# Kernel optimization log

Hardware: AMD Instinct MI355X
Metric: run time of the kernel (lower is better)

The kernel has to match this reference:

```python
import math
import jax, jax.numpy as jnp
from jax import lax

D_MODEL = 1024
BATCH = 16
SEQ = 4096
DEPTH = 2

GRID_W = 64
HEAD_DIM = D_MODEL // 16
GROUP_W = 4 * HEAD_DIM
MIX_WIDTH = 4 * GROUP_W
N_HEADS_A = 4
N_KV_A = 2
GQA_GROUP = N_HEADS_A // N_KV_A
N_HEADS_B = 4
MLA_Q_RANK = 3 * HEAD_DIM
MLA_KV_RANK = 2 * HEAD_DIM
MLA_NOPE = HEAD_DIM
MLA_ROPE = HEAD_DIM // 2
MLA_V = HEAD_DIM
N_HEADS_C = 4
DIFF_QK = HEAD_DIM // 2
DIFF_V = HEAD_DIM
N_HEADS_D = 4
NA_ROWS_MAX = 8
NA_COLS = 16
D_FF = 4 * D_MODEL
Q_BLOCK = 128
ROPE_BASE = 10000.0
EPS = 1e-6

A_COLS = (N_HEADS_A + 2 * N_KV_A) * HEAD_DIM
B_COLS = MLA_Q_RANK + MLA_KV_RANK + MLA_ROPE
C_COLS = 3 * GROUP_W
D_COLS = 3 * GROUP_W
IN_COLS = A_COLS + B_COLS + C_COLS + D_COLS
SPLITS = (A_COLS, A_COLS + B_COLS, A_COLS + B_COLS + C_COLS)


def rms_norm(x, g):
    xf = x.astype(jnp.float32)
    y = xf * lax.rsqrt(jnp.mean(xf * xf, axis=-1, keepdims=True) + EPS)
    return (y * g.astype(jnp.float32)).astype(x.dtype)


def rope_angles(pos, dim):
    inv = ROPE_BASE ** (-jnp.arange(0, dim, 2, dtype=jnp.float32) / dim)
    return pos.astype(jnp.float32)[:, None] * inv[None, :]


def apply_rope(x, ang):
    x1, x2 = jnp.split(x, 2, axis=-1)
    cos = jnp.cos(ang).astype(x.dtype)
    sin = jnp.sin(ang).astype(x.dtype)
    return jnp.concatenate([x1 * cos - x2 * sin, x1 * sin + x2 * cos], axis=-1)


def axial_rope(x, ang_row, ang_col):
    xr, xc = jnp.split(x, 2, axis=-1)
    return jnp.concatenate([apply_rope(xr, ang_row), apply_rope(xc, ang_col)], axis=-1)


def alibi_slopes(n_heads):
    return jnp.exp2(-8.0 * jnp.arange(1, n_heads + 1, dtype=jnp.float32) / n_heads)


def neighbourhood_index(n_tokens):
    rows = n_tokens // GRID_W
    kr = min(NA_ROWS_MAX, rows)
    kc = min(NA_COLS, GRID_W)
    t = jnp.arange(n_tokens, dtype=jnp.int32)
    r, c = t // GRID_W, t % GRID_W
    r0 = jnp.clip(r - kr // 2, 0, rows - kr)
    c0 = jnp.clip(c - kc // 2, 0, GRID_W - kc)
    key_r = r0[:, None, None] + jnp.arange(kr, dtype=jnp.int32)[None, :, None]
    key_c = c0[:, None, None] + jnp.arange(kc, dtype=jnp.int32)[None, None, :]
    idx = (key_r * GRID_W + key_c).reshape(n_tokens, kr * kc)
    dr = key_r - r[:, None, None] + (NA_ROWS_MAX - 1)
    dc = key_c - c[:, None, None] + (NA_COLS - 1)
    rel = (dr * (2 * NA_COLS - 1) + dc).reshape(n_tokens, kr * kc)
    return idx, rel


def sweep_query_blocks(block_fn, n_tokens):
    out = lax.map(block_fn, jnp.arange(n_tokens // Q_BLOCK))
    return jnp.moveaxis(out, 0, 1).reshape(out.shape[1], n_tokens, out.shape[-1])


def gqa_axial(u, q_gain, k_gain, ang_row, ang_col):
    b, s, _ = u.shape
    q, k, v = jnp.split(u, [N_HEADS_A * HEAD_DIM, (N_HEADS_A + N_KV_A) * HEAD_DIM], axis=-1)
    q = q.reshape(b, s, N_KV_A, GQA_GROUP, HEAD_DIM).transpose(0, 2, 3, 1, 4)
    k = k.reshape(b, s, N_KV_A, HEAD_DIM).transpose(0, 2, 1, 3)
    v = v.reshape(b, s, N_KV_A, HEAD_DIM).transpose(0, 2, 1, 3)
    q = axial_rope(rms_norm(q, q_gain), ang_row, ang_col)
    k = axial_rope(rms_norm(k, k_gain), ang_row, ang_col)
    scale = HEAD_DIM ** -0.5

    def block(i):
        qb = lax.dynamic_slice_in_dim(q, i * Q_BLOCK, Q_BLOCK, axis=3)
        sc = jnp.einsum('bkgqd,bksd->bkgqs', qb, k, preferred_element_type=jnp.float32) * scale
        p = jax.nn.softmax(sc, axis=-1).astype(v.dtype)
        o = jnp.einsum('bkgqs,bksd->bqkgd', p, v)
        return o.reshape(b, Q_BLOCK, N_HEADS_A * HEAD_DIM)

    return sweep_query_blocks(block, s)


def mla(u, cq_gain, ckv_gain, w_uq, w_ukv, ang_seq):
    b, s, _ = u.shape
    c_q, c_kv, k_rope = jnp.split(u, [MLA_Q_RANK, MLA_Q_RANK + MLA_KV_RANK], axis=-1)
    q = (rms_norm(c_q, cq_gain) @ w_uq).reshape(b, s, N_HEADS_B, MLA_NOPE + MLA_ROPE).transpose(0, 2, 1, 3)
    kv = (rms_norm(c_kv, ckv_gain) @ w_ukv).reshape(b, s, N_HEADS_B, MLA_NOPE + MLA_V).transpose(0, 2, 1, 3)
    q_nope, q_rope = jnp.split(q, [MLA_NOPE], axis=-1)
    k_nope, v = jnp.split(kv, [MLA_NOPE], axis=-1)
    q_rope = apply_rope(q_rope, ang_seq)
    k_rope = apply_rope(k_rope, ang_seq)
    scale = (MLA_NOPE + MLA_ROPE) ** -0.5

    def block(i):
        qn = lax.dynamic_slice_in_dim(q_nope, i * Q_BLOCK, Q_BLOCK, axis=2)
        qr = lax.dynamic_slice_in_dim(q_rope, i * Q_BLOCK, Q_BLOCK, axis=2)
        sc = (jnp.einsum('bhqd,bhsd->bhqs', qn, k_nope, preferred_element_type=jnp.float32)
              + jnp.einsum('bhqr,bsr->bhqs', qr, k_rope, preferred_element_type=jnp.float32)) * scale
        p = jax.nn.softmax(sc, axis=-1).astype(v.dtype)
        o = jnp.einsum('bhqs,bhsd->bqhd', p, v)
        return o.reshape(b, Q_BLOCK, N_HEADS_B * MLA_V)

    return sweep_query_blocks(block, s)


def diff_attention(u, lq1, lk1, lq2, lk2, g_head, slopes, lambda_init):
    b, s, _ = u.shape
    q, k, v = jnp.split(u, [GROUP_W, 2 * GROUP_W], axis=-1)
    q = q.reshape(b, s, N_HEADS_C, 2, DIFF_QK).transpose(0, 2, 3, 1, 4)
    k = k.reshape(b, s, N_HEADS_C, 2, DIFF_QK).transpose(0, 2, 3, 1, 4)
    v = v.reshape(b, s, N_HEADS_C, DIFF_V).transpose(0, 2, 1, 3)
    f32 = jnp.float32
    lam = (jnp.exp(jnp.sum(lq1.astype(f32) * lk1.astype(f32)))
           - jnp.exp(jnp.sum(lq2.astype(f32) * lk2.astype(f32))) + lambda_init)
    t = jnp.arange(s, dtype=jnp.int32)
    scale = DIFF_QK ** -0.5

    def block(i):
        qb = lax.dynamic_slice_in_dim(q, i * Q_BLOCK, Q_BLOCK, axis=3)
        qpos = i * Q_BLOCK + jnp.arange(Q_BLOCK, dtype=jnp.int32)
        dist = jnp.abs(qpos[:, None] - t[None, :]).astype(f32)
        bias = -slopes[:, None, None, None] * dist
        sc = jnp.einsum('bhmqd,bhmsd->bhmqs', qb, k, preferred_element_type=f32) * scale + bias
        p = jax.nn.softmax(sc, axis=-1)
        a = (p[:, :, 0] - lam * p[:, :, 1]).astype(v.dtype)
        o = jnp.einsum('bhqs,bhsd->bqhd', a, v)
        o = rms_norm(o, g_head) * (1.0 - lambda_init)
        return o.reshape(b, Q_BLOCK, N_HEADS_C * DIFF_V)

    return sweep_query_blocks(block, s)


def neighbourhood_attention(u, rel_bias, na_idx, na_rel):
    b, s, _ = u.shape
    q, k, v = jnp.split(u, [GROUP_W, 2 * GROUP_W], axis=-1)
    q = q.reshape(b, s, N_HEADS_D, HEAD_DIM)
    k = k.reshape(b, s, N_HEADS_D, HEAD_DIM)
    v = v.reshape(b, s, N_HEADS_D, HEAD_DIM)
    bias_flat = rel_bias.reshape(N_HEADS_D, -1).astype(jnp.float32)
    scale = HEAD_DIM ** -0.5

    def block(i):
        qb = lax.dynamic_slice_in_dim(q, i * Q_BLOCK, Q_BLOCK, axis=1)
        idx = lax.dynamic_slice_in_dim(na_idx, i * Q_BLOCK, Q_BLOCK, axis=0)
        rel = lax.dynamic_slice_in_dim(na_rel, i * Q_BLOCK, Q_BLOCK, axis=0)
        kb = jnp.take(k, idx, axis=1)
        vb = jnp.take(v, idx, axis=1)
        sc = (jnp.einsum('bqhd,bqnhd->bhqn', qb, kb, preferred_element_type=jnp.float32) * scale
              + jnp.take(bias_flat, rel, axis=1))
        p = jax.nn.softmax(sc, axis=-1).astype(v.dtype)
        o = jnp.einsum('bhqn,bqnhd->bqhd', p, vb)
        return o.reshape(b, Q_BLOCK, N_HEADS_D * HEAD_DIM)

    return sweep_query_blocks(block, s)


def setup_inputs(seed: int = 0) -> dict:
    key = jax.random.key(seed)
    ks = jax.random.split(key, 26)
    L = DEPTH

    def dense(k, fan_in, fan_out):
        return jax.random.normal(k, (L, fan_in, fan_out), jnp.float32) * fan_in ** -0.5

    def gain(k, dim):
        return 1.0 + 0.02 * jax.random.normal(k, (L, dim), jnp.float32)

    def small(k, shape, sc):
        return sc * jax.random.normal(k, shape, jnp.float32)

    return {
        'x': jax.random.normal(ks[0], (BATCH, SEQ, D_MODEL), jnp.float32),
        'norm_mix_pre': gain(ks[1], D_MODEL),
        'norm_mix_post': gain(ks[2], D_MODEL),
        'norm_mlp_pre': gain(ks[3], D_MODEL),
        'norm_mlp_post': gain(ks[4], D_MODEL),
        'w_in': dense(ks[5], D_MODEL, IN_COLS),
        'a_q_norm': gain(ks[6], HEAD_DIM),
        'a_k_norm': gain(ks[7], HEAD_DIM),
        'b_cq_norm': gain(ks[8], MLA_Q_RANK),
        'b_ckv_norm': gain(ks[9], MLA_KV_RANK),
        'b_w_uq': dense(ks[10], MLA_Q_RANK, N_HEADS_B * (MLA_NOPE + MLA_ROPE)),
        'b_w_ukv': dense(ks[11], MLA_KV_RANK, N_HEADS_B * (MLA_NOPE + MLA_V)),
        'c_lambda_q1': small(ks[12], (L, DIFF_QK), 0.1),
        'c_lambda_k1': small(ks[13], (L, DIFF_QK), 0.1),
        'c_lambda_q2': small(ks[14], (L, DIFF_QK), 0.1),
        'c_lambda_k2': small(ks[15], (L, DIFF_QK), 0.1),
        'd_rel_bias': small(ks[16], (L, N_HEADS_D, 2 * NA_ROWS_MAX - 1, 2 * NA_COLS - 1), 0.1),
        'g_out_a': gain(ks[17], GROUP_W),
        'g_out_b': gain(ks[18], GROUP_W),
        'g_out_c': gain(ks[19], DIFF_V),
        'g_out_d': gain(ks[20], GROUP_W),
        'w_out': dense(ks[21], MIX_WIDTH, D_MODEL),
        'w_up': dense(ks[22], D_MODEL, D_FF),
        'w_down': dense(ks[23], D_FF, D_MODEL),
    }


def reference(x, norm_mix_pre, norm_mix_post, norm_mlp_pre, norm_mlp_post, w_in,
              a_q_norm, a_k_norm, b_cq_norm, b_ckv_norm, b_w_uq, b_w_ukv,
              c_lambda_q1, c_lambda_k1, c_lambda_q2, c_lambda_k2, d_rel_bias,
              g_out_a, g_out_b, g_out_c, g_out_d, w_out, w_up, w_down):
    n_tokens = x.shape[1]
    t = jnp.arange(n_tokens, dtype=jnp.int32)
    ang_row = rope_angles(t // GRID_W, HEAD_DIM // 2)
    ang_col = rope_angles(t % GRID_W, HEAD_DIM // 2)
    ang_seq = rope_angles(t, MLA_ROPE)
    slopes = alibi_slopes(N_HEADS_C)
    na_idx, na_rel = neighbourhood_index(n_tokens)

    for l in range(DEPTH):
        h = rms_norm(x, norm_mix_pre[l])
        u = h @ w_in[l]
        ua, ub, uc, ud = jnp.split(u, SPLITS, axis=-1)
        oa = rms_norm(gqa_axial(ua, a_q_norm[l], a_k_norm[l], ang_row, ang_col), g_out_a[l])
        ob = rms_norm(mla(ub, b_cq_norm[l], b_ckv_norm[l], b_w_uq[l], b_w_ukv[l], ang_seq), g_out_b[l])
        lambda_init = 0.8 - 0.6 * math.exp(-0.3 * l)
        oc = diff_attention(uc, c_lambda_q1[l], c_lambda_k1[l], c_lambda_q2[l], c_lambda_k2[l],
                            g_out_c[l], slopes, lambda_init)
        od = rms_norm(neighbourhood_attention(ud, d_rel_bias[l], na_idx, na_rel), g_out_d[l])
        mix = jnp.concatenate([oa, ob, oc, od], axis=-1) @ w_out[l]
        x = x + rms_norm(mix, norm_mix_post[l])
        h = rms_norm(x, norm_mlp_pre[l])
        f = jnp.square(jax.nn.relu(h @ w_up[l])) @ w_down[l]
        x = x + rms_norm(f, norm_mlp_post[l])
    return x
```

## Files before the change

kernel.hip:

```cpp
#include <hip/hip_runtime.h>
#include <hip/hip_cooperative_groups.h>
#include <cstdio>
namespace cg = cooperative_groups;

#ifndef MK_ONE_LAUNCH
#define MK_ONE_LAUNCH 1
#endif

typedef unsigned short bf16_t;
typedef __attribute__((ext_vector_type(8))) short bf16x8;
typedef __attribute__((ext_vector_type(16))) float f32x16;
typedef __attribute__((ext_vector_type(2))) float f32x2;
typedef __attribute__((ext_vector_type(2))) __bf16 bf16x2_t;
#define DI __device__ __forceinline__
#define MFMA(a, b, c) __builtin_amdgcn_mfma_f32_32x32x16_bf16((a), (b), (c), 0, 0, 0)

constexpr int NT = 512;
constexpr int T_TOK = 65536;
constexpr int SEQ = 4096;
constexpr float EPS = 1e-6f;
constexpr float LOG2E = 1.4426950408889634f;
constexpr long SLOT_ELEMS = (long)T_TOK * 64;

constexpr size_t OFF_CTRL = 0;
// ... 446 lines not shown
    for (int tb = 0; tb < 2; ++tb) {
      const float* q = ssq + (size_t)(tok0 + tb * 32 + r) * 8;
      rs[tb] = frsq((q[0] + q[1] + q[2]) * (1.f / 192.f) + EPS) * (0.10206207261596575f * LOG2E);
    }
    epi_slot(acc, big + slot * SLOT_ELEMS, tok0, nullptr, (nt < 2) ? 0 : 2, tab, nullptr, rs);
  } else if (G == G_UKV) {
    const int slot = SL_BKN + nt * 2 + wn;
    float rs[2];
#pragma unroll
    for (int tb = 0; tb < 2; ++tb) {
      const float* q = ssq + (size_t)(tok0 + tb * 32 + r) * 8;
      rs[tb] = frsq((q[3] + q[4]) * (1.f / 128.f) + EPS);
    }
    epi_slot(acc, big + slot * SLOT_ELEMS, tok0, nullptr, 0, tab, nullptr, rs,
             (unsigned*)(p.ws + OFF_KMAX) + (layer * 16 + (tok0 >> 12)) * 32 + KM_BN + nt * 2 + wn);
  } else if (G == G_OUT || G == G_DOWN) {
    float* out = (float*)(p.ws + OFF_MIX);
#pragma unroll
    for (int tb = 0; tb < 2; ++tb)
#pragma unroll
      for (int nb = 0; nb < 2; ++nb)
#pragma unroll
        for (int g = 0; g < 4; ++g) {
          float4 v = make_float4(acc[nb][tb][4 * g], acc[nb][tb][4 * g + 1], acc[nb][tb][4 * g + 2], acc[nb][tb][4 * g + 3]);
          *(float4*)(out + (size_t)(tok0 + tb * 32 + r) * 1024 + n0 + wn * 64 + nb * 32 + 8 * g + 4 * h) = v;
        }
  } else {
#pragma unroll
    for (int tb = 0; tb < 2; ++tb)
#pragma unroll
      for (int nb = 0; nb < 2; ++nb)
#pragma unroll
        for (int g = 0; g < 4; ++g) {
          float v0 = fmaxf(acc[nb][tb][4 * g], 0.f), v1 = fmaxf(acc[nb][tb][4 * g + 1], 0.f);
          float v2 = fmaxf(acc[nb][tb][4 * g + 2], 0.f), v3 = fmaxf(acc[nb][tb][4 * g + 3], 0.f);
          uint2 u;
          u.x = pk_bf16(v0 * v0, v1 * v1);
          u.y = pk_bf16(v2 * v2, v3 * v3);
          *(uint2*)(big + (size_t)(tok0 + tb * 32 + r) * 4096 + n0 + wn * 64 + nb * 32 + 8 * g + 4 * h) = u;
        }
  }
}


namespace pg8 {
#define PG8_LAS __attribute__((address_space(3)))
typedef float f32x4 __attribute__((ext_vector_type(4)));
typedef unsigned u32x4 __attribute__((ext_vector_type(4)));
constexpr int BM = 256, BK = 64, HALF = 128, HTB = HALF * BK * 2, STAGE_BYTES = 8 * HTB, NXCD = 8, WGM = 8;
DI int lds_byte(int r, int c) { const int st = (r >> 4) * 2 + (c >> 5), rr = r & 15, cc = c & 31, ob = rr * 64 + cc * 2; return st * 1024 + (ob ^ (((ob >> 9) & 1) << 5)); }
DI void stage_rc(int b, int& R, int& C) { const int st = b / 1024, sb = b % 1024, swz = sb ^ (((sb >> 9) & 1) << 5); R = (st >> 1) * 16 + swz / 64; C = (st & 1) * 32 + (swz % 64) / 2; }
DI int perm32(int rho) { const int n = rho >> 4, i = rho & 15; return 8 * (i >> 2) + 4 * n + (i & 3); }
struct Unit { int pm, pn; };
struct Gemm { const bf16_t* A; const bf16_t* Bt; int M, N, K; };
struct StaticOrder {
  int nM, nN, nwg, G, c, rev;
  DI void init(int M, int N, int G_, int c_, int rev_ = 0) { nM = M / BM; nN = N / BM; nwg = nM * nN; G = G_; c = c_; rev = rev_; }
  DI bool next(int i, Unit& u) const {
    const int cntu = (c < nwg) ? (nwg - c + G - 1) / G : 0;
    if (i >= cntu) return false;
    const long L = (long)(rev ? cntu - 1 - i : i) * G + c;
    int wgid = (int)L; { const int q = nwg / NXCD, r = nwg % NXCD, xcd = wgid % NXCD, off = wgid / NXCD; wgid = (xcd < r ? xcd * (q + 1) : r * (q + 1) + (xcd - r) * q) + off; }
    const int nig = WGM * nN, gid = wgid / nig, fm = gid * WGM, gsz = (nM - fm) < WGM ? (nM - fm) : WGM;
    u.pm = fm + ((wgid % nig) % gsz); u.pn = (wgid % nig) / gsz; return true;
  }
};

template <class Epi>
DI void gemm_phase(PG8_LAS unsigned char* lds, const Gemm g, const StaticOrder& S, const Epi& E) {
  const int tid = otid(), wid = __builtin_amdgcn_readfirstlane(tid >> 6), lane = tid & 63, wr = wid >> 2, wc = wid & 3, fr = lane & 15, fq = lane >> 4;
  const int K = g.K, nt = K / BK;
  unsigned voffA[2], voffB[2];
#pragma unroll
  for (int i = 0; i < 2; ++i) { int R, C; stage_rc(tid * 16 + i * 8192, R, C);
    const int Rb = ((R >> 5) << 6) + (Epi::BMAP ? perm32(R & 31) : (R & 31));
    voffA[i] = (unsigned)(R * K + C) * 2u; voffB[i] = (unsigned)(Rb * K + C) * 2u; }
  const size_t kstep = (size_t)(BK * 2);
  const size_t hstep = (size_t)HALF * K * 2;
  const size_t hstepB = (size_t)32 * K * 2;
  const size_t tstep = 2 * hstep;
  const unsigned ldsw = (unsigned)wid * 1024u;
  const int aoff = lds_byte(wr * 64 + fr, fq * 8), boff = lds_byte(wc * 32 + fr, fq * 8);
#define PG8_SA(b, h) (((b) * 2 + (h)) * HTB)
#define PG8_SB(b, h) ((4 + (b) * 2 + (h)) * HTB)
#define PG8_STAGE(bufoff, gbase, voff) do { _Pragma("unroll") for (int _i = 0; _i < 2; ++_i) \
    __builtin_amdgcn_global_load_lds((const unsigned*)((const char*)(gbase) + (voff)[_i]), (PG8_LAS unsigned*)(lds + (bufoff) + ldsw + _i * 8192), 16, 0, 0); } while (0)
#define PG8_LDA(dst, b, h) do { _Pragma("unroll") for (int m = 0; m < 4; ++m) _Pragma("unroll") for (int k = 0; k < 2; ++k) dst[m][k] = *(const PG8_LAS bf16x8*)(lds + PG8_SA(b, h) + aoff + m * 2048 + k * 1024); } while (0)
#define PG8_LDB(dst, b, h) do { _Pragma("unroll") for (int n = 0; n < 2; ++n) _Pragma("unroll") for (int k = 0; k < 2; ++k) dst[n][k] = *(const PG8_LAS bf16x8*)(lds + PG8_SB(b, h) + boff + n * 2048 + k * 1024); } while (0)
#define PG8_MMA(ai, bj, At, Bt) do { __builtin_amdgcn_s_setprio(1); _Pragma("unroll") for (int m = 0; m < 4; ++m) _Pragma("unroll") for (int n = 0; n < 2; ++n) _Pragma("unroll") for (int k = 0; k < 2; ++k) \
    acc[ai][bj][m][n] = __builtin_amdgcn_mfma_f32_16x16x32_bf16(Bt[n][k], At[m][k], acc[ai][bj][m][n], 0, 0, 0); __builtin_amdgcn_s_setprio(0); } while (0)
#define PG8_WAIT_V(n) asm volatile("s_waitcnt vmcnt(" #n ")" ::: "memory")
#define PG8_WAIT_L(n) asm volatile("s_waitcnt lgkmcnt(" #n ")" ::: "memory")
#define PG8_BAR __builtin_amdgcn_s_barrier()
#define PG8_SCHED __builtin_amdgcn_sched_barrier(0)
  Unit cur, nxt; int ui = 0;
  if (!S.next(0, cur)) return;
  f32x4 acc[2][2][4][2];
#pragma unroll
  for (int a = 0; a < 2; ++a)
#pragma unroll
    for (int b = 0; b < 2; ++b)
#pragma unroll
      for (int m = 0; m < 4; ++m)
#pragma unroll
        for (int n = 0; n < 2; ++n) acc[a][b][m][n] = (f32x4){0.f, 0.f, 0.f, 0.f};
  bf16x8 At[4][2], B0[2][2], B1[2][2];
  const char* cA = (const char*)g.A + (size_t)cur.pm * tstep; const char* cB = (const char*)g.Bt + (size_t)cur.pn * tstep;
  PG8_STAGE(PG8_SB(0, 0), cB, voffB); PG8_STAGE(PG8_SA(0, 0), cA, voffA); PG8_STAGE(PG8_SB(0, 1), cB + hstepB, voffB); PG8_STAGE(PG8_SA(0, 1), cA + hstep, voffA);
  if (wr == 1) PG8_BAR;
  PG8_WAIT_V(4); PG8_BAR;
  PG8_STAGE(PG8_SB(1, 0), cB + kstep, voffB); PG8_STAGE(PG8_SA(1, 0), cA + kstep, voffA); PG8_STAGE(PG8_SB(1, 1), cB + hstepB + kstep, voffB);
  PG8_WAIT_V(6); PG8_BAR;
  for (;;) {
    const bool has_next = S.next(ui + 1, nxt);
    const char* nA = has_next ? (const char*)g.A + (size_t)nxt.pm * tstep : cA; const char* nB = has_next ? (const char*)g.Bt + (size_t)nxt.pn * tstep : cB;
    for (int t = 0; t < nt; t += 2) {
      const bool last = (t == nt - 2);
      const char* a1 = cA + (size_t)(t + 1) * kstep;
      const char* a2 = last ? nA : cA + (size_t)(t + 2) * kstep; const char* b2 = last ? nB : cB + (size_t)(t + 2) * kstep;
      const char* a3 = a2 + kstep; const char* b3 = b2 + kstep;
      PG8_LDB(B0, 0, 0); PG8_SCHED; PG8_LDA(At, 0, 0); PG8_STAGE(PG8_SA(1, 1), a1 + hstep, voffA);
      PG8_WAIT_L(8); PG8_BAR; PG8_WAIT_L(0); PG8_MMA(0, 0, At, B0); PG8_BAR; PG8_SCHED;
      PG8_LDB(B1, 0, 1); PG8_STAGE(PG8_SB(0, 0), b2, voffB);
      PG8_BAR; PG8_WAIT_L(0); PG8_MMA(0, 1, At, B1); PG8_BAR;
      PG8_LDA(At, 0, 1); PG8_STAGE(PG8_SA(0, 0), a2, voffA);
      PG8_BAR; PG8_WAIT_L(0); PG8_MMA(1, 0, At, B0); PG8_BAR; PG8_SCHED;
      PG8_STAGE(PG8_SB(0, 1), b2 + hstepB, voffB);
      PG8_WAIT_V(6); PG8_BAR; PG8_MMA(1, 1, At, B1); PG8_BAR;
      PG8_LDB(B0, 1, 0); PG8_SCHED; PG8_LDA(At, 1, 0); PG8_STAGE(PG8_SA(0, 1), a2 + hstep, voffA);
      PG8_WAIT_L(8); PG8_BAR; PG8_WAIT_L(0); PG8_MMA(0, 0, At, B0); PG8_BAR; PG8_SCHED;
      PG8_LDB(B1, 1, 1); PG8_STAGE(PG8_SB(1, 0), b3, voffB);
      PG8_BAR; PG8_WAIT_L(0); PG8_MMA(0, 1, At, B1); PG8_BAR;
      PG8_LDA(At, 1, 1); PG8_STAGE(PG8_SA(1, 0), a3, voffA);
      PG8_BAR; PG8_WAIT_L(0); PG8_MMA(1, 0, At, B0); PG8_BAR; PG8_SCHED;
      PG8_STAGE(PG8_SB(1, 1), b3 + hstepB, voffB);
      PG8_WAIT_V(6); PG8_BAR; PG8_MMA(1, 1, At, B1); PG8_BAR;
    }
    E(acc, cur, wr, wc, fr, fq);
    if (!has_next) break;
#pragma unroll
    for (int a = 0; a < 2; ++a)
#pragma unroll
      for (int b = 0; b < 2; ++b)
#pragma unroll
        for (int m = 0; m < 4; ++m)
#pragma unroll
          for (int n = 0; n < 2; ++n) acc[a][b][m][n] = (f32x4){0.f, 0.f, 0.f, 0.f};
    cur = nxt; cA = nA; cB = nB; ++ui;
  }
  PG8_WAIT_V(0);
  if (wr == 0) PG8_BAR;
  PG8_BAR;
#undef PG8_SA
#undef PG8_SB
#undef PG8_STAGE
#undef PG8_LDA
#undef PG8_LDB
#undef PG8_MMA
#undef PG8_WAIT_V
#undef PG8_WAIT_L
#undef PG8_BAR
#undef PG8_SCHED
}

struct EpiIn {
  static constexpr int BMAP = 0;
  const Params* p; int layer; const float* rstd;
  DI void operator()(const f32x4 (&acc)[2][2][4][2], const Unit& u, int wr, int wc, int fr, int fq) const {
    const int slot = 4 * u.pn + wc;
    bf16_t* dst = (bf16_t*)(p->ws + OFF_BIG) + (size_t)slot * SLOT_ELEMS;
    const float2* tab = (const float2*)(p->ws + OFF_ROPE);
    float* ssq_out = nullptr; const float* gain = nullptr; int rope = 0; float scale = 1.f;
    if (slot < 4) { gain = p->in[I_AQN] + layer * 64; rope = 1; scale = 0.125f * LOG2E; }
    else if (slot < 6) { gain = p->in[I_AKN] + layer * 64; rope = 1; }
    else if (slot < 10) { scale = 0.17677669529663687f * LOG2E; }
    else if (slot < 14) { }
    else if (slot < 18) { scale = 0.125f * LOG2E; }
    else if (slot < 22) { }
    else if (slot < 27) { ssq_out = (float*)(p->ws + OFF_SSQ) + (slot - 22); }
    else { rope = 2; }
    const bool is_k = (slot == 4) || (slot == 5) || (slot >= 10 && slot < 14) || (slot >= 18 && slot < 22) || (slot == 27);
    float kmx0 = 0.f, kmx1 = 0.f;
// ... 104 lines not shown
      const int vslot = 4 * u.pm + 2 * ai + wr;
      if (vslot < 10) {
        bf16_t* dst = big + (size_t)(SL_AV + vslot) * SLOT_ELEMS;
#pragma unroll
        for (int m = 0; m < 4; ++m) {
          const int dim = 16 * m + fr;
#pragma unroll
          for (int bj = 0; bj < 2; ++bj) {
            const int tgrp = 256 * u.pn + 64 * wc + 32 * bj + (fq >> 1) * 16;
            const int b = tgrp >> 12, s = tgrp & (SEQ - 1);
            const f32x4 a = acc[ai][bj][m][0] * rs[bj][0], c = acc[ai][bj][m][1] * rs[bj][1];
            uint2 w0, w1;
            w0.x = pk_bf16(a[0], a[1]); w0.y = pk_bf16(a[2], a[3]);
            w1.x = pk_bf16(c[0], c[1]); w1.y = pk_bf16(c[2], c[3]);
            bf16_t* gp = dst + ((size_t)(b * 64 + dim)) * SEQ + s + (fq & 1) * 4;
            *(uint2*)gp = w0;
            *(uint2*)(gp + 8) = w1;
          }
        }
      }
    }
  }
};

struct EpiB16 {
  static constexpr int BMAP = 1;
  bf16_t* C; int ldc;
  DI void operator()(const f32x4 (&acc)[2][2][4][2], const Unit& u, int wr, int wc, int fr, int fq) const {
#pragma unroll
    for (int ai = 0; ai < 2; ++ai)
#pragma unroll
      for (int m = 0; m < 4; ++m) {
        bf16_t* rowp = C + (size_t)(256 * u.pm + 128 * ai + 64 * wr + 16 * m + fr) * ldc + 256 * u.pn + 64 * wc + 8 * fq;
#pragma unroll
        for (int bj = 0; bj < 2; ++bj) {
          const f32x4 a = acc[ai][bj][m][0], b = acc[ai][bj][m][1];
          u32x4 w;
          w.x = pk_bf16(a[0], a[1]); w.y = pk_bf16(a[2], a[3]); w.z = pk_bf16(b[0], b[1]); w.w = pk_bf16(b[2], b[3]);
          *(u32x4*)(rowp + 32 * bj) = w;
        }
      }
  }
};

struct EpiRelu2 {
  static constexpr int BMAP = 1;
  bf16_t* O; int ldc; const float* rstd;
  DI void operator()(const f32x4 (&acc)[2][2][4][2], const Unit& u, int wr, int wc, int fr, int fq) const {
#pragma unroll
    for (int ai = 0; ai < 2; ++ai)
#pragma unroll
      for (int m = 0; m < 4; ++m) {
        const int tok = 256 * u.pm + 128 * ai + 64 * wr + 16 * m + fr;
        bf16_t* rowp = O + (size_t)tok * ldc + 256 * u.pn + 64 * wc + 8 * fq;
        const float rsx = rstd[tok];
#pragma unroll
        for (int bj = 0; bj < 2; ++bj) {
          f32x4 a = acc[ai][bj][m][0], b = acc[ai][bj][m][1];
#pragma unroll
          for (int j = 0; j < 4; ++j) { a[j] = fmaxf(a[j], 0.f) * rsx; a[j] *= a[j]; b[j] = fmaxf(b[j], 0.f) * rsx; b[j] *= b[j]; }
          u32x4 w;
          w.x = pk_bf16(a[0], a[1]); w.y = pk_bf16(a[2], a[3]); w.z = pk_bf16(b[0], b[1]); w.w = pk_bf16(b[2], b[3]);
          *(u32x4*)(rowp + 32 * bj) = w;
        }
      }
  }
};
}

template <int G>
DI void phase_gemm8(const Params& p, int layer, char* smem) {
  PG8_LAS unsigned char* lds = (PG8_LAS unsigned char*)smem;
  bf16_t* big = (bf16_t*)(p.ws + OFF_BIG);
  const bf16_t* act = (const bf16_t*)(p.ws + OFF_ACT);
  const float* rstd = (const float*)(p.ws + OFF_RSTD);
  pg8::StaticOrder S;
  if (G == G_IN) {
    const bf16_t* W = (const bf16_t*)(p.ws + OFF_WIN) + (size_t)layer * 2560 * 1024;
    { pg8::Gemm g{act, W, T_TOK, 1792, 1024}; S.init(T_TOK, 1792, gridDim.x, blockIdx.x); pg8::EpiIn E{&p, layer, rstd}; pg8::gemm_phase(lds, g, S, E); }
    { pg8::Gemm g{W + (size_t)1792 * 1024, act, 768, T_TOK, 1024}; S.init(768, T_TOK, gridDim.x, blockIdx.x); pg8::EpiVt E{big, rstd}; pg8::gemm_phase(lds, g, S, E); }
  } else if (G == G_OUT) {
    const bf16_t* W = (const bf16_t*)(p.ws + OFF_WOUT) + (size_t)layer * 1024 * 1024;
    pg8::Gemm g{(const bf16_t*)(p.ws + OFF_OCAT), W, T_TOK, 1024, 1024}; S.init(T_TOK, 1024, gridDim.x, blockIdx.x); pg8::EpiB16 E{(bf16_t*)(p.ws + OFF_MIX), 1024}; pg8::gemm_phase(lds, g, S, E);
  } else if (G == G_UP) {
    const bf16_t* W = (const bf16_t*)(p.ws + OFF_WUP) + (size_t)layer * 4096 * 1024;
    pg8::Gemm g{act, W, T_TOK, 4096, 1024}; S.init(T_TOK, 4096, gridDim.x, blockIdx.x); pg8::EpiRelu2 E{big, 4096, rstd}; pg8::gemm_phase(lds, g, S, E);
  } else {
    const bf16_t* W = (const bf16_t*)(p.ws + OFF_WDN) + (size_t)layer * 1024 * 4096;
    pg8::Gemm g{big, W, T_TOK, 1024, 4096}; S.init(T_TOK, 1024, gridDim.x, blockIdx.x, 1); pg8::EpiB16 E{(bf16_t*)(p.ws + OFF_MIX), 1024}; pg8::gemm_phase(lds, g, S, E);
  }
}

constexpr int A_VOFF = 26624, A_STAGE = 26624 + 64 * 272, A_BIAS = 2 * A_STAGE, A_STASH = 98304;
constexpr int V_ROW = 272;

struct NaInfo { int r0q, c0, rq, cq; const float* sb; };

template <int NCH, int MODE, bool BOUND>
DI void flash_head(const bf16_t* q0p, const bf16_t* q1p, const bf16_t* q2p, const bf16_t* k0p, const bf16_t* k1p, const bf16_t* k2p,
                   const bf16_t* vt, int b, int qtok, int t0, int t1, float slope2, const NaInfo& na, char* smem,
                   f32x16& o0, f32x16& o1, float negM) {
  constexpr int KSTR = NCH * 64 + 16;
  const int tid = otid(), lane = tid & 63, r = lane & 31, h = lane >> 5;
  bf16x8 qf[NCH][2];
#pragma unroll
  for (int c = 0; c < NCH; ++c) {
    const bf16_t* qp = (c == 0) ? q0p : (c == 1) ? q1p : q2p;
#pragma unroll
    for (int ks = 0; ks < 2; ++ks) qf[c][ks] = *(const bf16x8*)(qp + (size_t)qtok * 64 + ks * 16 + 8 * h);
  }
  const int krow = tid >> 2, kseg = tid & 3;
  const size_t koff_g = ((size_t)b * SEQ + krow) * 64 + kseg * 8;
  const int kdst = krow * KSTR + kseg * 16;
  const int vd = tid >> 4, vseg = tid & 15;
  const bf16_t* vsrc = vt + ((size_t)b * 64 + vd) * SEQ + vseg * 8;
  const int vdst = A_VOFF + vd * V_ROW + vseg * 16;
  uint4 kr0, kr1, kr2, vr0, vr1;
  auto gload_k = [&](int t) {
    kr0 = *(const uint4*)(k0p + koff_g + (size_t)t * 128 * 64);
    if (NCH > 1) kr1 = *(const uint4*)(k1p + koff_g + (size_t)t * 128 * 64);
    if (NCH > 2) kr2 = *(const uint4*)(k2p + koff_g + (size_t)t * 128 * 64);
  };
  auto gload_v = [&](int t) {
    vr0 = *(const uint4*)(vsrc + t * 128);
    vr1 = *(const uint4*)(vsrc + (size_t)32 * SEQ + t * 128);
  };
  auto lstore = [&](char* st) {
    *(uint4*)(st + kdst) = kr0;
    if (NCH > 1) *(uint4*)(st + kdst + 64) = kr1;
    if (NCH > 2) *(uint4*)(st + kdst + 128) = kr2;
    *(uint4*)(st + vdst) = vr0;
    *(uint4*)(st + vdst + 32 * V_ROW) = vr1;
  };
  kr1 = make_uint4(0, 0, 0, 0); kr2 = kr1;
  gload_k(t0); gload_v(t0);
  lstore(smem);
  __syncthreads();

#pragma unroll
  for (int c = 0; c < NCH; ++c)
#pragma unroll
    for (int ks = 0; ks < 2; ++ks) asm volatile("" : "+v"(qf[c][ks]));
// ... 532 lines not shown
      const uint4 w = *(const uint4*)(qp + (size_t)qtokB * 64 + ks * 16 + 8 * h);
      qsB += bf_lo(w.x) * bf_lo(w.x) + bf_hi(w.x) * bf_hi(w.x) + bf_lo(w.y) * bf_lo(w.y) + bf_hi(w.y) * bf_hi(w.y)
           + bf_lo(w.z) * bf_lo(w.z) + bf_hi(w.z) * bf_hi(w.z) + bf_lo(w.w) * bf_lo(w.w) + bf_hi(w.w) * bf_hi(w.w);
    }
  }
  qsA += xhalf(qsA); qsB += xhalf(qsB);
  const float M = sqrtf(fmaxf(qsA, qsB)) * kmax_pad;
  int* flag = (int*)(smem + A_BIAS + 8192 + 16);
  if (otid() == 0) *flag = 0;
  __syncthreads();
  if (!(M < 64.f)) *flag = 1;
  __syncthreads();
  if (*flag) {
    NaInfo nz; nz.r0q = 0; nz.c0 = 0; nz.rq = 0; nz.cq = 0; nz.sb = nullptr;
    flash_head<3, 0, false>(q0p, q1p, q2p, k0p, k1p, k2p, vt, b, qtokA, 0, 32, 0.f, nz, smem, oA0, oA1, 0.f);
    flash_head<3, 0, false>(q0p, q1p, q2p, k0p, k1p, k2p, vt, b, qtokB, 0, 32, 0.f, nz, smem, oB0, oB1, 0.f);
  } else flash_mla2<true>(q0p, q1p, q2p, k0p, k1p, k2p, vt, b, qtokA, qtokB, smem, oA0, oA1, oB0, oB1);
}

DI float kmax_load(const Params& p, int layer, int b, int idx) {
  return __uint_as_float(((const unsigned*)(p.ws + OFF_KMAX))[(layer * 16 + b) * 32 + idx]);
}

constexpr int N_ITEMS_XCD = 208;

DI void store_o(bf16_t* dst  , const f32x16& o0, const f32x16& o1, int h) {
#pragma unroll
  for (int g = 0; g < 4; ++g) {
    uint2 u;
    u.x = pk_bf16(o0[4 * g], o0[4 * g + 1]); u.y = pk_bf16(o0[4 * g + 2], o0[4 * g + 3]);
    *(uint2*)(dst + 8 * g + 4 * h) = u;
    u.x = pk_bf16(o1[4 * g], o1[4 * g + 1]); u.y = pk_bf16(o1[4 * g + 2], o1[4 * g + 3]);
    *(uint2*)(dst + 32 + 8 * g + 4 * h) = u;
  }
}

DI void phase_attn(const Params& p, int layer, char* smem) {
  unsigned* ctr = (unsigned*)(p.ws + OFF_CTRL) + layer * 8;
  int qsel = 0;
  int* s_item = (int*)(smem + A_BIAS + 8192);
  float* sbias = (float*)(smem + A_BIAS);
  const bf16_t* big = (const bf16_t*)(p.ws + OFF_BIG);
  bf16_t* ocat = (bf16_t*)(p.ws + OFF_OCAT);
  NaInfo na0; na0.r0q = 0; na0.c0 = 0; na0.rq = 0; na0.cq = 0; na0.sb = sbias;
  for (;;) {
    const int tid = otid(), lane = tid & 63, wave = tid >> 6, r = lane & 31, h = lane >> 5;
    __syncthreads();
    const int xq = (blockIdx.x + qsel) & 7;
    if (tid == 0) *s_item = (int)atomicAdd(ctr + xq, 1u);
    __syncthreads();
    const int it = *s_item;
    if (it >= N_ITEMS_XCD) { if (++qsel >= 8) break; continue; }
    if (it < 16) {
      const int b = 2 * xq + 1 - ((it >> 3) & 1), q5 = it & 7;
      const int qtokA = b * SEQ + q5 * 512 + wave * 64 + r, qtokB = qtokA + 32;
      float ssqA = 0.f, ssqB = 0.f;
      for (int hd = 0; hd < 4; ++hd) {
        f32x16 o0, o1, u0, u1;
        const bf16_t* qn = big + (SL_BQN + hd) * SLOT_ELEMS;
        const bf16_t* qr = big + (SL_BQR + (hd >> 1)) * SLOT_ELEMS + (hd & 1) * 32;
        const bf16_t* kn = big + (SL_BKN + hd) * SLOT_ELEMS;
        const bf16_t* krp = big + SL_KR * SLOT_ELEMS;
        const float km = sqrtf(kmax_load(p, layer, b, KM_BN + hd) + kmax_load(p, layer, b, KM_BR)) * 1.01f;
        flash_mla2_auto(qn, qn + 32, qr, kn, kn + 32, krp, big + (SL_BV + hd) * SLOT_ELEMS, b, qtokA, qtokB, smem, o0, o1, u0, u1, km);
#pragma unroll
        for (int i = 0; i < 16; ++i) { ssqA += o0[i] * o0[i] + o1[i] * o1[i]; ssqB += u0[i] * u0[i] + u1[i] * u1[i]; }
        const int tid2 = otid(), tA = b * SEQ + q5 * 512 + (tid2 >> 6) * 64 + (tid2 & 31), h2 = (tid2 >> 5) & 1;
        store_o(ocat + (size_t)tA * 1024 + 256 + hd * 64, o0, o1, h2);
        store_o(ocat + (size_t)(tA + 32) * 1024 + 256 + hd * 64, u0, u1, h2);
      }
      ssqA += xhalf(ssqA); ssqB += xhalf(ssqB);
      const float rstdA = frsq(ssqA * (1.f / 256.f) + EPS), rstdB = frsq(ssqB * (1.f / 256.f) + EPS);
      const int tid3 = otid(), tA3 = b * SEQ + q5 * 512 + (tid3 >> 6) * 64 + (tid3 & 31), h3 = (tid3 >> 5) & 1;
#pragma unroll 4
      for (int j = 0; j < 64; ++j) {
        const int tk = (j < 32) ? tA3 : tA3 + 32;
        const float rs = (j < 32) ? rstdA : rstdB;
        uint2* a = (uint2*)(ocat + (size_t)tk * 1024 + 256 + 8 * (j & 31) + 4 * h3);
        uint2 u = *a;
        u.x = pk_bf16(bf_lo(u.x) * rs, bf_hi(u.x) * rs);
        u.y = pk_bf16(bf_lo(u.y) * rs, bf_hi(u.y) * rs);
        *a = u;
      }
    } else if (it < 48) {
      const int x = it - 16;
      const int b = 2 * xq + 1 - ((x >> 4) & 1), qb = x & 15;
      const int qtok = b * SEQ + qb * 256 + wave * 32 + r;
      float ssq = 0.f;
      for (int pr = 0; pr < 2; ++pr) {
        f32x16 o0, o1, u0, u1;
        const bf16_t* qa = big + (SL_AQ + 2 * pr) * SLOT_ELEMS;
        const bf16_t* qb2 = big + (SL_AQ + 2 * pr + 1) * SLOT_ELEMS;
        const bf16_t* k = big + (SL_AK + pr) * SLOT_ELEMS;
        const float km = sqrtf(kmax_load(p, layer, b, KM_A + pr)) * 1.01f;
        flash_dual_auto<1>(qa, qa + 32, qb2, qb2 + 32, k, k + 32, big + (SL_AV + pr) * SLOT_ELEMS, b, qtok, 0.f, smem, o0, o1, u0, u1, km, km);
#pragma unroll
        for (int i = 0; i < 16; ++i) ssq += o0[i] * o0[i] + o1[i] * o1[i] + u0[i] * u0[i] + u1[i] * u1[i];
        const int tid2 = otid(), qtok2 = b * SEQ + qb * 256 + (tid2 >> 6) * 32 + (tid2 & 31), h2 = (tid2 >> 5) & 1;
        store_o(ocat + (size_t)qtok2 * 1024 + (2 * pr) * 64, o0, o1, h2);
        store_o(ocat + (size_t)qtok2 * 1024 + (2 * pr + 1) * 64, u0, u1, h2);
      }
      ssq += xhalf(ssq);
      const float rstd = frsq(ssq * (1.f / 256.f) + EPS);
#pragma unroll
      for (int j = 0; j < 32; ++j) {
        uint2* a = (uint2*)(ocat + (size_t)qtok * 1024 + 8 * j + 4 * h);
        uint2 u = *a;
        u.x = pk_bf16(bf_lo(u.x) * rstd, bf_hi(u.x) * rstd);
        u.y = pk_bf16(bf_lo(u.y) * rstd, bf_hi(u.y) * rstd);
        *a = u;
      }
    } else if (it < 144 || it >= 176) {
      int hd, bsel, qb;
      if (it < 112) { const int x = it - 48; hd = 3 - (x >> 5); bsel = (x >> 4) & 1; qb = x & 15; }
      else if (it < 144) { const int x = it - 112; hd = 1; bsel = x >> 4; qb = x & 15; }
      else { const int x = it - 176; hd = 0; bsel = x >> 4; qb = x & 15; }
      const int b = 2 * xq + 1 - bsel;
      const int qtok = b * SEQ + qb * 256 + wave * 32 + r;
      const float li = ((const float*)(p.ws + OFF_CTRL))[16 + layer * 2 + 1];
      const float lam = ((const float*)(p.ws + OFF_CTRL))[16 + layer * 2];
      const float slope2 = exp2f(-2.f * (float)(hd + 1)) * LOG2E;
      const bf16_t* q = big + (SL_CQ + hd) * SLOT_ELEMS;
      const bf16_t* k = big + (SL_CK + hd) * SLOT_ELEMS;
      const bf16_t* v = big + (SL_CV + hd) * SLOT_ELEMS;
      f32x16 a0, a1, c0, c1;
      const float km0 = sqrtf(kmax_load(p, layer, b, KM_C + hd * 2)) * 1.01f, km1 = sqrtf(kmax_load(p, layer, b, KM_C + hd * 2 + 1)) * 1.01f;
      flash_dual_auto<2>(q, q, q + 32, q + 32, k, k + 32, v, b, qtok, slope2, smem, a0, a1, c0, c1, km0, km1);
      float ssq = 0.f;
#pragma unroll
      for (int i = 0; i < 16; ++i) {
        a0[i] -= lam * c0[i]; a1[i] -= lam * c1[i];
        ssq += a0[i] * a0[i] + a1[i] * a1[i];
      }
      ssq += xhalf(ssq);
      const float rstd = frsq(ssq * (1.f / 64.f) + EPS) * (1.f - li);
      const float* gc = p.in[I_GC] + layer * 64;
#pragma unroll
      for (int i = 0; i < 16; ++i) {
        a0[i] *= rstd * gc[crow(i, h)];
        a1[i] *= rstd * gc[32 + crow(i, h)];
      }
      store_o(ocat + (size_t)qtok * 1024 + 512 + hd * 64, a0, a1, h);
    } else {
      const int x = it - 144, b = 2 * xq + 1 - (x >> 4), R4 = x & 15;
      const int qtok = b * SEQ + R4 * 256 + wave * 32 + r;
      for (int e = tid; e < 4 * 465; e += NT) sbias[e] = p.in[I_RELB][layer * 4 * 465 + e] * LOG2E;
      NaInfo na;
      na.rq = R4 * 4 + (wave >> 1);
      na.cq = (wave & 1) * 32 + r;
      na.r0q = min(max(na.rq - 4, 0), 56);
      na.c0 = min(max(na.cq - 8, 0), 48);
      const int t0 = min(max(R4 * 4 - 4, 0), 56) >> 1, t1 = ((min(max(R4 * 4 + 3 - 4, 0), 56) + 7) >> 1) + 1;
      float ssq = 0.f;
      for (int hd = 0; hd < 4; ++hd) {
        f32x16 o0, o1;
        na.sb = sbias + hd * 465;
        const bf16_t* q = big + (SL_DQ + hd) * SLOT_ELEMS;
        const bf16_t* k = big + (SL_DK + hd) * SLOT_ELEMS;
        const float km = sqrtf(kmax_load(p, layer, b, KM_D + hd)) * 1.01f;
        const float addb = ((const float*)(p.ws + OFF_CTRL))[32 + layer * 4 + hd];
        flash_auto<2, 2>(q, q + 32, q, k, k + 32, k, big + (SL_DV + hd) * SLOT_ELEMS, b, qtok, t0, t1, 0.f, na, smem, o0, o1, km, addb);
#pragma unroll
        for (int i = 0; i < 16; ++i) ssq += o0[i] * o0[i] + o1[i] * o1[i];
        store_o(ocat + (size_t)qtok * 1024 + 768 + hd * 64, o0, o1, h);
      }
      ssq += xhalf(ssq);
      const float rstd = frsq(ssq * (1.f / 256.f) + EPS);
#pragma unroll
      for (int j = 0; j < 32; ++j) {
        uint2* a = (uint2*)(ocat + (size_t)qtok * 1024 + 768 + 8 * j + 4 * h);
        uint2 u = *a;
        u.x = pk_bf16(bf_lo(u.x) * rstd, bf_hi(u.x) * rstd);
        u.y = pk_bf16(bf_lo(u.y) * rstd, bf_hi(u.y) * rstd);
        *a = u;
      }
    }
  }
}


#define XB_TMO      128
#define XB_XCNT(j)  (256  + 64 * (j))
#define XB_XSUB(j)  (1280 + 64 * (j))
#define XB_XGEN(j)  (2304 + 64 * (j))
#define XB_TOP      3328
#define XB_TOPGEN   3392
#define XCD_BAR_WORDS 3456
#define XB_SPIN_CAP (1u << 20)
DI unsigned xb_ld(unsigned* p)              { return __hip_atomic_load(p, __ATOMIC_RELAXED, __HIP_MEMORY_SCOPE_AGENT); }
DI unsigned xb_add(unsigned* p, unsigned v) { return __hip_atomic_fetch_add(p, v, __ATOMIC_RELAXED, __HIP_MEMORY_SCOPE_AGENT); }
DI unsigned xb_xcc_id() { return (unsigned)__builtin_amdgcn_s_getreg((3 << 11) | 20) & 0xFu; }
#define XB_SPIN(cond, bar) do { unsigned _sp = 0; while (cond) { __builtin_amdgcn_s_sleep(1); \
    if ((++_sp & 255u) == 0u) { if (xb_ld(&(bar)[XB_TMO])) break; if (_sp > XB_SPIN_CAP) { atomicAdd(&(bar)[XB_TMO], 1u); break; } } } } while (0)
struct XcdBarrier { unsigned* bar; unsigned x; volatile PG8_LAS unsigned* st; };
DI XcdBarrier xcd_barrier_post(unsigned* bar, volatile PG8_LAS unsigned* st) {
  XcdBarrier b; b.bar = bar; b.x = xb_xcc_id(); b.st = st;
  if (threadIdx.x == 0) (void)xb_add(&bar[XB_XCNT(b.x)], 1u);
// ... 121 lines not shown
```

Baseline: 6.422 ms.

## Store up-projection output in K-tiled layout and remap batch-to-XCD assignment

The relu² up-projection epilogue now writes its output in a tiled layout of 256-row by 64-column blocks, and the down-projection GEMM reads its A operand through a new ktm mode with matching strides. Each staged A tile therefore becomes one contiguous chunk instead of 64-element pieces spread across 4096-wide rows, which is meant to improve DRAM and cache locality. The attention work items also change which batches each XCD handles, from 2*xq+{0,1} to xq and xq+8, which changes cache locality and load balance across dies. The risk is that the OFF_MIX path or any other reader of the big buffer could now assume the wrong layout.

Result: no change. 6.374 ms (-0.7%).

```diff
diff --git a/kernel.hip b/kernel.hip
--- a/kernel.hip
+++ b/kernel.hip
@@ -522,7 +522,7 @@
 DI void stage_rc(int b, int& R, int& C) { const int st = b / 1024, sb = b % 1024, swz = sb ^ (((sb >> 9) & 1) << 5); R = (st >> 1) * 16 + swz / 64; C = (st & 1) * 32 + (swz % 64) / 2; }
 DI int perm32(int rho) { const int n = rho >> 4, i = rho & 15; return 8 * (i >> 2) + 4 * n + (i & 3); }
 struct Unit { int pm, pn; };
-struct Gemm { const bf16_t* A; const bf16_t* Bt; int M, N, K; };
+struct Gemm { const bf16_t* A; const bf16_t* Bt; int M, N, K; int ktm = 0; };
 struct StaticOrder {
   int nM, nN, nwg, G, c, rev;
   DI void init(int M, int N, int G_, int c_, int rev_ = 0) { nM = M / BM; nN = N / BM; nwg = nM * nN; G = G_; c = c_; rev = rev_; }
@@ -544,11 +544,14 @@
 #pragma unroll
   for (int i = 0; i < 2; ++i) { int R, C; stage_rc(tid * 16 + i * 8192, R, C);
     const int Rb = ((R >> 5) << 6) + (Epi::BMAP ? perm32(R & 31) : (R & 31));
-    voffA[i] = (unsigned)(R * K + C) * 2u; voffB[i] = (unsigned)(Rb * K + C) * 2u; }
+    voffA[i] = (unsigned)(R * (g.ktm ? 64 : K) + C) * 2u; voffB[i] = (unsigned)(Rb * K + C) * 2u; }
   const size_t kstep = (size_t)(BK * 2);
   const size_t hstep = (size_t)HALF * K * 2;
   const size_t hstepB = (size_t)32 * K * 2;
   const size_t tstep = 2 * hstep;
+  const size_t kstepA = g.ktm ? (size_t)256 * 64 * 2 : kstep;
+  const size_t hstepA = g.ktm ? (size_t)HALF * 64 * 2 : hstep;
+  const size_t tstepA = g.ktm ? (size_t)(K / 64) * 256 * 64 * 2 : tstep;
   const unsigned ldsw = (unsigned)wid * 1024u;
   const int aoff = lds_byte(wr * 64 + fr, fq * 8), boff = lds_byte(wc * 32 + fr, fq * 8);
 #define PG8_SA(b, h) (((b) * 2 + (h)) * HTB)
@@ -575,21 +578,21 @@
 #pragma unroll
         for (int n = 0; n < 2; ++n) acc[a][b][m][n] = (f32x4){0.f, 0.f, 0.f, 0.f};
   bf16x8 At[4][2], B0[2][2], B1[2][2];
-  const char* cA = (const char*)g.A + (size_t)cur.pm * tstep; const char* cB = (const char*)g.Bt + (size_t)cur.pn * tstep;
-  PG8_STAGE(PG8_SB(0, 0), cB, voffB); PG8_STAGE(PG8_SA(0, 0), cA, voffA); PG8_STAGE(PG8_SB(0, 1), cB + hstepB, voffB); PG8_STAGE(PG8_SA(0, 1), cA + hstep, voffA);
+  const char* cA = (const char*)g.A + (size_t)cur.pm * tstepA; const char* cB = (const char*)g.Bt + (size_t)cur.pn * tstep;
+  PG8_STAGE(PG8_SB(0, 0), cB, voffB); PG8_STAGE(PG8_SA(0, 0), cA, voffA); PG8_STAGE(PG8_SB(0, 1), cB + hstepB, voffB); PG8_STAGE(PG8_SA(0, 1), cA + hstepA, voffA);
   if (wr == 1) PG8_BAR;
   PG8_WAIT_V(4); PG8_BAR;
-  PG8_STAGE(PG8_SB(1, 0), cB + kstep, voffB); PG8_STAGE(PG8_SA(1, 0), cA + kstep, voffA); PG8_STAGE(PG8_SB(1, 1), cB + hstepB + kstep, voffB);
+  PG8_STAGE(PG8_SB(1, 0), cB + kstep, voffB); PG8_STAGE(PG8_SA(1, 0), cA + kstepA, voffA); PG8_STAGE(PG8_SB(1, 1), cB + hstepB + kstep, voffB);
   PG8_WAIT_V(6); PG8_BAR;
   for (;;) {
     const bool has_next = S.next(ui + 1, nxt);
-    const char* nA = has_next ? (const char*)g.A + (size_t)nxt.pm * tstep : cA; const char* nB = has_next ? (const char*)g.Bt + (size_t)nxt.pn * tstep : cB;
+    const char* nA = has_next ? (const char*)g.A + (size_t)nxt.pm * tstepA : cA; const char* nB = has_next ? (const char*)g.Bt + (size_t)nxt.pn * tstep : cB;
     for (int t = 0; t < nt; t += 2) {
       const bool last = (t == nt - 2);
-      const char* a1 = cA + (size_t)(t + 1) * kstep;
-      const char* a2 = last ? nA : cA + (size_t)(t + 2) * kstep; const char* b2 = last ? nB : cB + (size_t)(t + 2) * kstep;
-      const char* a3 = a2 + kstep; const char* b3 = b2 + kstep;
-      PG8_LDB(B0, 0, 0); PG8_SCHED; PG8_LDA(At, 0, 0); PG8_STAGE(PG8_SA(1, 1), a1 + hstep, voffA);
+      const char* a1 = cA + (size_t)(t + 1) * kstepA;
+      const char* a2 = last ? nA : cA + (size_t)(t + 2) * kstepA; const char* b2 = last ? nB : cB + (size_t)(t + 2) * kstep;
+      const char* a3 = a2 + kstepA; const char* b3 = b2 + kstep;
+      PG8_LDB(B0, 0, 0); PG8_SCHED; PG8_LDA(At, 0, 0); PG8_STAGE(PG8_SA(1, 1), a1 + hstepA, voffA);
       PG8_WAIT_L(8); PG8_BAR; PG8_WAIT_L(0); PG8_MMA(0, 0, At, B0); PG8_BAR; PG8_SCHED;
       PG8_LDB(B1, 0, 1); PG8_STAGE(PG8_SB(0, 0), b2, voffB);
       PG8_BAR; PG8_WAIT_L(0); PG8_MMA(0, 1, At, B1); PG8_BAR;
@@ -597,7 +600,7 @@
       PG8_BAR; PG8_WAIT_L(0); PG8_MMA(1, 0, At, B0); PG8_BAR; PG8_SCHED;
       PG8_STAGE(PG8_SB(0, 1), b2 + hstepB, voffB);
       PG8_WAIT_V(6); PG8_BAR; PG8_MMA(1, 1, At, B1); PG8_BAR;
-      PG8_LDB(B0, 1, 0); PG8_SCHED; PG8_LDA(At, 1, 0); PG8_STAGE(PG8_SA(0, 1), a2 + hstep, voffA);
+      PG8_LDB(B0, 1, 0); PG8_SCHED; PG8_LDA(At, 1, 0); PG8_STAGE(PG8_SA(0, 1), a2 + hstepA, voffA);
       PG8_WAIT_L(8); PG8_BAR; PG8_WAIT_L(0); PG8_MMA(0, 0, At, B0); PG8_BAR; PG8_SCHED;
       PG8_LDB(B1, 1, 1); PG8_STAGE(PG8_SB(1, 0), b3, voffB);
       PG8_BAR; PG8_WAIT_L(0); PG8_MMA(0, 1, At, B1); PG8_BAR;
@@ -808,7 +811,7 @@
 #pragma unroll
       for (int m = 0; m < 4; ++m) {
         const int tok = 256 * u.pm + 128 * ai + 64 * wr + 16 * m + fr;
-        bf16_t* rowp = O + (size_t)tok * ldc + 256 * u.pn + 64 * wc + 8 * fq;
+        bf16_t* rowp = O + (size_t)(tok >> 8) * ((size_t)ldc * 256) + (size_t)(4 * u.pn + wc) * (256 * 64) + (size_t)(tok & 255) * 64 + 8 * fq;
         const float rsx = rstd[tok];
 #pragma unroll
         for (int bj = 0; bj < 2; ++bj) {
@@ -843,7 +846,7 @@
     pg8::Gemm g{act, W, T_TOK, 4096, 1024}; S.init(T_TOK, 4096, gridDim.x, blockIdx.x); pg8::EpiRelu2 E{big, 4096, rstd}; pg8::gemm_phase(lds, g, S, E);
   } else {
     const bf16_t* W = (const bf16_t*)(p.ws + OFF_WDN) + (size_t)layer * 1024 * 4096;
-    pg8::Gemm g{big, W, T_TOK, 1024, 4096}; S.init(T_TOK, 1024, gridDim.x, blockIdx.x, 1); pg8::EpiB16 E{(bf16_t*)(p.ws + OFF_MIX), 1024}; pg8::gemm_phase(lds, g, S, E);
+    pg8::Gemm g{big, W, T_TOK, 1024, 4096, 1}; S.init(T_TOK, 1024, gridDim.x, blockIdx.x, 1); pg8::EpiB16 E{(bf16_t*)(p.ws + OFF_MIX), 1024}; pg8::gemm_phase(lds, g, S, E);
   }
 }
 
@@ -1482,7 +1485,7 @@
     const int it = *s_item;
     if (it >= N_ITEMS_XCD) { if (++qsel >= 8) break; continue; }
     if (it < 16) {
-      const int b = 2 * xq + 1 - ((it >> 3) & 1), q5 = it & 7;
+      const int b = xq + 8 * ((it >> 3) & 1), q5 = it & 7;
       const int qtokA = b * SEQ + q5 * 512 + wave * 64 + r, qtokB = qtokA + 32;
       float ssqA = 0.f, ssqB = 0.f;
       for (int hd = 0; hd < 4; ++hd) {
@@ -1514,7 +1517,7 @@
       }
     } else if (it < 48) {
       const int x = it - 16;
-      const int b = 2 * xq + 1 - ((x >> 4) & 1), qb = x & 15;
+      const int b = xq + 8 * ((x >> 4) & 1), qb = x & 15;
       const int qtok = b * SEQ + qb * 256 + wave * 32 + r;
       float ssq = 0.f;
       for (int pr = 0; pr < 2; ++pr) {
@@ -1545,7 +1548,7 @@
       if (it < 112) { const int x = it - 48; hd = 3 - (x >> 5); bsel = (x >> 4) & 1; qb = x & 15; }
       else if (it < 144) { const int x = it - 112; hd = 1; bsel = x >> 4; qb = x & 15; }
       else { const int x = it - 176; hd = 0; bsel = x >> 4; qb = x & 15; }
-      const int b = 2 * xq + 1 - bsel;
+      const int b = xq + 8 * bsel;
       const int qtok = b * SEQ + qb * 256 + wave * 32 + r;
       const float li = ((const float*)(p.ws + OFF_CTRL))[16 + layer * 2 + 1];
       const float lam = ((const float*)(p.ws + OFF_CTRL))[16 + layer * 2];
@@ -1572,7 +1575,7 @@
       }
       store_o(ocat + (size_t)qtok * 1024 + 512 + hd * 64, a0, a1, h);
     } else {
-      const int x = it - 144, b = 2 * xq + 1 - (x >> 4), R4 = x & 15;
+      const int x = it - 144, b = xq + 8 * (x >> 4), R4 = x & 15;
       const int qtok = b * SEQ + R4 * 256 + wave * 32 + r;
       for (int e = tid; e < 4 * 465; e += NT) sbias[e] = p.in[I_RELB][layer * 4 * 465 + e] * LOG2E;
       NaInfo na;
```
